# Optimization experiments

Measured on AMD Instinct MI355X. Metric: run time of the kernel, lower is better.

The kernel has to match this reference:

```python
"""Hybrid chunk-causal encoder trunk: DEPTH layers of
  x += W_o( sum_b sigmoid(gate_b(n(x))) * P_b(mixer_b(n(x))) ),  x += SwiGLU(n(x))
with three parallel token mixers fed by one combined input projection:
  A: Griffin RG-LRU recurrent branch (causal conv4 + real-gated linear recurrence, GeLU gate)
  B: gMLP spatial gating over 128-position groups (causal lower-triangular per channel group)
  C: differential attention (QK-norm, shared T5 relative bias, block-causal 64-frame chunk mask)
Input x: (BATCH, SEQ, D_MODEL) float32. Output: (BATCH, SEQ, D_MODEL).
"""
import math
import jax, jax.numpy as jnp
from jax import lax
import numpy as np

D_MODEL = 1024
BATCH = 2
SEQ = 16384
DEPTH = 4

CHUNK = 64
Q_BLOCK = 128
LRU_WIDTH = 256
LRU_HEADS = 4
LRU_HEAD_DIM = LRU_WIDTH // LRU_HEADS
CONV_WIDTH = 4
LRU_C = 8.0
SG_WIDTH = 256
SG_GROUPS = 4
SG_GROUP_DIM = SG_WIDTH // SG_GROUPS
SG_LEN = 128
ATTN_HEADS = 4
ATTN_QK_DIM = 64
ATTN_V_DIM = 2 * ATTN_QK_DIM
ATTN_QK_TOTAL = ATTN_HEADS * 2 * ATTN_QK_DIM
ATTN_WIDTH = ATTN_HEADS * ATTN_V_DIM
N_BUCKETS = 32
MAX_DISTANCE = 2048
N_BRANCH = 3
FFN_HIDDEN = -(-8 * D_MODEL // (3 * 256)) * 256
EPS = 1e-6

_IN_SIZES = (LRU_WIDTH, LRU_WIDTH, SG_WIDTH, SG_WIDTH, ATTN_QK_TOTAL, ATTN_QK_TOTAL, ATTN_WIDTH, N_BRANCH * D_MODEL)
IN_COLS = sum(_IN_SIZES)
IN_SPLITS = tuple(int(s) for s in np.cumsum(_IN_SIZES)[:-1])


def rms_norm(x, g):
    x32 = x.astype(jnp.float32)
    y = x32 * lax.rsqrt(jnp.mean(x32 * x32, axis=-1, keepdims=True) + EPS)
    return (y * g.astype(jnp.float32)).astype(x.dtype)


def layer_norm(x, g, b):
    x32 = x.astype(jnp.float32)
    mu = jnp.mean(x32, axis=-1, keepdims=True)
    var = jnp.mean(jnp.square(x32 - mu), axis=-1, keepdims=True)
    y = (x32 - mu) * lax.rsqrt(var + EPS)
    return (y * g.astype(jnp.float32) + b.astype(jnp.float32)).astype(x.dtype)


def rglru_branch(xa, ga, conv_w, conv_b, wa, ba, wi, bi, lam):
    B, S, _ = xa.shape
    xp = jnp.pad(xa, ((0, 0), (CONV_WIDTH - 1, 0), (0, 0)))
    xc = conv_b
    for tap in range(CONV_WIDTH):
        xc = xc + xp[:, tap:tap + S] * conv_w[tap]
    xh = xc.reshape(B, S, LRU_HEADS, LRU_HEAD_DIM)
    r = jax.nn.sigmoid(jnp.einsum('bshi,hij->bshj', xh, wa).reshape(B, S, LRU_WIDTH) + ba)
    i = jax.nn.sigmoid(jnp.einsum('bshi,hij->bshj', xh, wi).reshape(B, S, LRU_WIDTH) + bi)
    log_a = (-LRU_C * jax.nn.softplus(-lam.astype(jnp.float32))) * r.astype(jnp.float32)
    a = jnp.exp(log_a)
    mult = jnp.sqrt(-jnp.expm1(2.0 * log_a))
    bterm = mult * (i * xc).astype(jnp.float32)

    def combine(left, right):
        a1, b1 = left
        a2, b2 = right
        return a1 * a2, a2 * b1 + b2

    _, h = lax.associative_scan(combine, (a, bterm), axis=1)
    return h.astype(xa.dtype) * jax.nn.gelu(ga)


def spatial_gating_branch(u, v, ln_g, ln_b, w_s, b_s):
    B, S, _ = v.shape
    vn = layer_norm(v, ln_g, ln_b)
    vb = vn.reshape(B, S // SG_LEN, SG_LEN, SG_GROUPS, SG_GROUP_DIM)
    causal = jnp.tril(jnp.ones((SG_LEN, SG_LEN), dtype=bool))
    ws = jnp.where(causal, w_s, jnp.zeros_like(w_s))
    mixed = jnp.einsum('gts,bnsgc->bntgc', ws, vb) + b_s.T[None, None, :, :, None]
    return u * mixed.reshape(B, S, SG_WIDTH)


def t5_bucket(rel):
    half = N_BUCKETS // 2
    max_exact = half // 2
    ret = jnp.where(rel > 0, half, 0)
    n = jnp.abs(rel)
    nf = jnp.maximum(n, 1).astype(jnp.float32)
    large = max_exact + (jnp.log(nf / max_exact) / math.log(MAX_DISTANCE / max_exact)
                         * (half - max_exact)).astype(jnp.int32)
    large = jnp.minimum(large, half - 1)
    return ret + jnp.where(n < max_exact, n, large)


def diff_attention_branch(q, k, v, q_g, k_g, lq1, lk1, lq2, lk2, sub_g, rel_bias, lam_init):
    B, S, _ = q.shape
    H, dk = ATTN_HEADS, ATTN_QK_DIM
    q = rms_norm(q.reshape(B, S, H, 2, dk), q_g) * (dk ** -0.5)
    k = rms_norm(k.reshape(B, S, H, 2, dk), k_g)
    v = v.reshape(B, S, H, ATTN_V_DIM)
    f32 = jnp.float32
    lam = (jnp.exp(jnp.sum(lq1.astype(f32) * lk1.astype(f32)))
           - jnp.exp(jnp.sum(lq2.astype(f32) * lk2.astype(f32))) + lam_init)
    nb = S // Q_BLOCK
    qb = q.reshape(B, nb, Q_BLOCK, H, 2, dk).transpose(1, 0, 2, 3, 4, 5)
    k_pos = jnp.arange(S, dtype=jnp.int32)
    k_chunk = k_pos // CHUNK

    def block(args):
        qi, blk = args
        q_pos = blk * Q_BLOCK + jnp.arange(Q_BLOCK, dtype=jnp.int32)
        bias = rel_bias[t5_bucket(k_pos[None, :] - q_pos[:, None])]
        allowed = k_chunk[None, :] <= (q_pos // CHUNK)[:, None]
        s = (jnp.einsum('bqhcd,bkhcd->bhcqk', qi, k).astype(f32)
             + bias.transpose(2, 0, 1)[None, :, None].astype(f32))
        s = jnp.where(allowed, s, -jnp.inf)
        p = jax.nn.softmax(s, axis=-1)
        attn = p[:, :, 0] - lam * p[:, :, 1]
        return jnp.einsum('bhqk,bkhe->bqhe', attn.astype(v.dtype), v)

    o = lax.map(block, (qb, jnp.arange(nb, dtype=jnp.int32)))
    o = o.transpose(1, 0, 2, 3, 4).reshape(B, S, H, ATTN_V_DIM)
    o = rms_norm(o, sub_g) * (1.0 - lam_init)
    return o.reshape(B, S, ATTN_WIDTH)


def setup_inputs(seed: int = 0) -> dict:
    key = jax.random.key(seed)
    ks = iter(jax.random.split(key, 40))
    f32 = jnp.float32

    def nrm(shape, scale):
        return jax.random.normal(next(ks), shape, f32) * scale

    def gain(shape):
        return 1.0 + nrm(shape, 0.02)

    L, D = DEPTH, D_MODEL
    u = jax.random.uniform(next(ks), (L, LRU_WIDTH), f32, 0.9, 0.999)
    s = u ** (1.0 / LRU_C)
    lru_lambda = jnp.log(s) - jnp.log1p(-s)
    return {
        "x": nrm((BATCH, SEQ, D), 1.0),
        "ln1_g": gain((L, D)),
        "w_in": nrm((L, D, IN_COLS), D ** -0.5),
        "b_gate": nrm((L, N_BRANCH * D), 0.01),
        "conv_w": nrm((L, CONV_WIDTH, LRU_WIDTH), CONV_WIDTH ** -0.5),
        "conv_b": nrm((L, LRU_WIDTH), 0.01),
        "lru_wa": nrm((L, LRU_HEADS, LRU_HEAD_DIM, LRU_HEAD_DIM), LRU_HEAD_DIM ** -0.5),
        "lru_ba": nrm((L, LRU_WIDTH), 0.01),
        "lru_wi": nrm((L, LRU_HEADS, LRU_HEAD_DIM, LRU_HEAD_DIM), LRU_HEAD_DIM ** -0.5),
        "lru_bi": nrm((L, LRU_WIDTH), 0.01),
        "lru_lambda": lru_lambda,
        "sg_ln_g": gain((L, SG_WIDTH)),
        "sg_ln_b": nrm((L, SG_WIDTH), 0.01),
        "sg_w": nrm((L, SG_GROUPS, SG_LEN, SG_LEN), SG_LEN ** -0.5),
        "sg_b": 1.0 + nrm((L, SG_GROUPS, SG_LEN), 0.01),
        "q_norm_g": gain((L, ATTN_QK_DIM)),
        "k_norm_g": gain((L, ATTN_QK_DIM)),
        "lambda_q1": nrm((L, ATTN_QK_DIM), 0.1),
        "lambda_k1": nrm((L, ATTN_QK_DIM), 0.1),
        "lambda_q2": nrm((L, ATTN_QK_DIM), 0.1),
        "lambda_k2": nrm((L, ATTN_QK_DIM), 0.1),
        "subln_g": gain((L, ATTN_V_DIM)),
        "rel_bias": nrm((N_BUCKETS, ATTN_HEADS), 0.5),
        "w_pa": nrm((L, LRU_WIDTH, D), LRU_WIDTH ** -0.5),
        "w_pb": nrm((L, SG_WIDTH, D), SG_WIDTH ** -0.5),
        "w_pc": nrm((L, ATTN_WIDTH, D), ATTN_WIDTH ** -0.5),
        "w_o": nrm((L, D, D), D ** -0.5),
        "ln2_g": gain((L, D)),
        "w_ff_gate": nrm((L, D, FFN_HIDDEN), D ** -0.5),
        "w_ff_up": nrm((L, D, FFN_HIDDEN), D ** -0.5),
        "w_ff_down": nrm((L, FFN_HIDDEN, D), FFN_HIDDEN ** -0.5),
    }


def reference(x, ln1_g, w_in, b_gate, conv_w, conv_b, lru_wa, lru_ba, lru_wi, lru_bi, lru_lambda,
              sg_ln_g, sg_ln_b, sg_w, sg_b, q_norm_g, k_norm_g, lambda_q1, lambda_k1, lambda_q2,
              lambda_k2, subln_g, rel_bias, w_pa, w_pb, w_pc, w_o, ln2_g, w_ff_gate, w_ff_up,
              w_ff_down):
    B, S, D = x.shape
    for l in range(DEPTH):
        lam_init = 0.8 - 0.6 * math.exp(-0.3 * l)
        h = rms_norm(x, ln1_g[l])
        proj = h @ w_in[l]
        xa, ga, u, v, q, k, vv, gates = jnp.split(proj, IN_SPLITS, axis=-1)
        ya = rglru_branch(xa, ga, conv_w[l], conv_b[l], lru_wa[l], lru_ba[l], lru_wi[l], lru_bi[l],
                          lru_lambda[l])
        yb = spatial_gating_branch(u, v, sg_ln_g[l], sg_ln_b[l], sg_w[l], sg_b[l])
        yc = diff_attention_branch(q, k, vv, q_norm_g[l], k_norm_g[l], lambda_q1[l], lambda_k1[l],
                                   lambda_q2[l], lambda_k2[l], subln_g[l], rel_bias, lam_init)
        g = jax.nn.sigmoid(gates + b_gate[l]).reshape(B, S, N_BRANCH, D)
        merged = (g[:, :, 0] * (ya @ w_pa[l]) + g[:, :, 1] * (yb @ w_pb[l])
                  + g[:, :, 2] * (yc @ w_pc[l]))
        x = x + merged @ w_o[l]
        h2 = rms_norm(x, ln2_g[l])
        x = x + (jax.nn.silu(h2 @ w_ff_gate[l]) * (h2 @ w_ff_up[l])) @ w_ff_down[l]
    return x
```

## Files before the change

kernel.hip:

```cpp
#include <hip/hip_runtime.h>
#include <hip/hip_cooperative_groups.h>
#include <hip/hip_bf16.h>
#include <cstdio>
#include <cstdint>
#include <cmath>
namespace cg = cooperative_groups;
namespace pg8 {
#define PG8_LAS __attribute__((address_space(3)))
typedef unsigned short bf16_t;
typedef short bf16x8 __attribute__((ext_vector_type(8)));
typedef float f32x4 __attribute__((ext_vector_type(4)));
typedef unsigned u32x4 __attribute__((ext_vector_type(4)));
constexpr int BM = 256, BK = 64, HALF = 128, HTB = HALF * BK * 2  , STAGE_BYTES = 8 * HTB, NXCD = 8, WGM = 8;

__host__ __device__ __forceinline__ int lds_byte(int r, int c) { const int st = (r >> 4) * 2 + (c >> 5), rr = r & 15, cc = c & 31, ob = rr * 64 + cc * 2; return st * 1024 + (ob ^ (((ob >> 9) & 1) << 5)); }
__host__ __device__ __forceinline__ void stage_rc(int b, int& R, int& C) { const int st = b / 1024, sb = b % 1024, swz = sb ^ (((sb >> 9) & 1) << 5); R = (st >> 1) * 16 + swz / 64; C = (st & 1) * 32 + (swz % 64) / 2; }
__host__ __device__ __forceinline__ int perm32(int rho) { const int n = rho >> 4, i = rho & 15; return 8 * (i >> 2) + 4 * n + (i & 3); }

struct Unit { int pm, pn; };
struct Gemm { const bf16_t* A; const bf16_t* Bt; int M, N, K, lda; };

struct StaticOrder {
    int nM, nN, nwg, G, c;
    __host__ __device__ void init(int M, int N, int G_, int c_) { nM = M / BM; nN = N / BM; nwg = nM * nN; G = G_; c = c_; }
// ... 378 lines not shown
__device__ __forceinline__ void convert_small(bf16_t* sm, int tid, int bid, int G) {
    for (int idx = bid * 512 + tid; idx < NL * SMALL_PER_LAYER; idx += G * 512) {
        const int l = idx / SMALL_PER_LAYER, e = idx % SMALL_PER_LAYER; float v;
        if (e < 32768) { const int e2 = e & 16383, hd = e2 >> 12, o = (e2 >> 6) & 63, i = e2 & 63; const float* src = (e < 16384) ? kin(6) : kin(8); v = src[(size_t)((l * 4 + hd) * 64 + i) * 64 + o]; }
        else { const int e2 = e - 32768, t = (e2 >> 7) & 127, s = e2 & 127; v = (s <= t) ? kin(13)[(size_t)l * 65536 + e2] : 0.f; }
        sm[idx] = f2bf(v);
    }
}
__device__ __forceinline__ void x_pass(const float* x, bf16_t* xb, float* ssq, int lane, int gw, int NGW) {
    for (int m = gw; m < MT; m += NGW) {
        const f32x4* xr = (const f32x4*)(x + (size_t)m * DM) + lane; u32x2* o = (u32x2*)(xb + (size_t)m * DM) + lane; float ss = 0.f;
#pragma unroll
        for (int j = 0; j < 4; ++j) { const f32x4 v = xr[64 * j]; ss += (v[0] * v[0] + v[1] * v[1]) + (v[2] * v[2] + v[3] * v[3]); u32x2 w; w.x = pk2(v[0], v[1]); w.y = pk2(v[2], v[3]); o[64 * j] = w; }
        ss = wave_sum(ss, lane);
        if (lane < 16) ssq[(size_t)m * 16 + lane] = (lane == 0) ? ss : 0.f;
    }
}
__device__ __forceinline__ void qk_norm(bf16_t* proj, bf16_t* outp, int opitch, const float* qg, const float* kg, int lane, int gw, int NGW) {
    const int d0 = (lane * 8) & 63; float gq[8], gk[8];
#pragma unroll
    for (int e = 0; e < 8; ++e) { gq[e] = qg[d0 + e] * (0.125f * LOG2E); gk[e] = kg[d0 + e]; }
    for (int m = gw; m < MT; m += NGW) {
        bf16_t* base = proj + (size_t)m * PJ + 1024;
#pragma unroll
        for (int i = 0; i < 2; ++i) { const u32x4* p = (const u32x4*)(base + (lane + 64 * i) * 8); const u32x4 v = *p; u32x4* po = (u32x4*)(outp + (size_t)m * opitch + (lane + 64 * i) * 8);
            float f[8] = {bflo(v.x), bfhi(v.x), bflo(v.y), bfhi(v.y), bflo(v.z), bfhi(v.z), bflo(v.w), bfhi(v.w)};
            float ss = 0.f;
#pragma unroll
            for (int e = 0; e < 8; ++e) ss += f[e] * f[e];
            ss += shx(ss, 1, lane); ss += shx(ss, 2, lane); ss += shx(ss, 4, lane);
            const float rs = __builtin_amdgcn_rsqf(ss * (1.f / 64.f) + EPS);
#pragma unroll
            for (int e = 0; e < 8; ++e) f[e] *= rs * (i == 0 ? gq[e] : gk[e]);
            u32x4 w; w.x = pk2(f[0], f[1]); w.y = pk2(f[2], f[3]); w.z = pk2(f[4], f[5]); w.w = pk2(f[6], f[7]); *po = w; }
    }
}

constexpr int LRU_XA = 0, LRU_XP = 528, LRU_CW = 35392;
struct LruP { const float *cw, *cb, *ba, *bi, *lam; const bf16_t *waT, *wiT; };
template <bool FINAL> __device__ __forceinline__ void lru_unit(LAS unsigned char* lds, bf16_t* proj, bf16_t* outp, int opitch, float* agg, const LruP& P, int b, int chunk, int tid) {
    const int lane = tid & 63, r = lane & 31, h = lane >> 5, w = __builtin_amdgcn_readfirstlane(tid >> 6), hd = w >> 1, cbk = w & 1;
    const size_t Rb = (size_t)b * SEQ; const int t0 = chunk * 64;
    for (int c = tid; c < 67 * 32; c += 512) { const int j = c >> 5, cc = c & 31, tok = t0 - 3 + j; u32x4 v = {0u, 0u, 0u, 0u};
        if (tok >= 0) v = *(const u32x4*)(proj + (Rb + tok) * PJ + cc * 8);
        *(LAS u32x4*)(lds + LRU_XA + j * LRU_XP + cc * 16) = v; }
    LAS float* CWl = (LAS float*)(lds + LRU_CW);
    for (int i = tid; i < 1280; i += 512) CWl[i] = (i < 1024) ? P.cw[i] : P.cb[i - 1024];
    __syncthreads();
    const int oc = hd * 64 + cbk * 32 + r;
    float Hc = 0.f;
    if (FINAL) {
        const int mid = chunk >> 1, lo = h ? mid : 0, hi2 = h ? chunk : mid; float PA = 1.f, PH = 0.f;
        const f32x2* ap = (const f32x2*)agg + ((size_t)b * 256) * 256 + oc;
#pragma unroll 4
        for (int j = lo; j < hi2; ++j) { const f32x2 q = ap[(size_t)j * 256]; PH = q.x * PH + q.y; PA *= q.x; }
        const float oPA = shx(PA, 32, lane), oPH = shx(PH, 32, lane);
        Hc = h ? (PA * oPH + PH) : (oPA * PH + oPH);
        asm volatile("" : "+v"(Hc));
    }
    const float cw0 = CWl[oc], cw1 = CWl[256 + oc], cw2 = CWl[512 + oc], cw3 = CWl[768 + oc], cbv = CWl[1024 + oc];
    const float bav = P.ba[oc], biv = P.bi[oc], elam = __builtin_amdgcn_exp2f(-P.lam[oc] * LOG2E), cl = -8.f * ((elam < 0.03f) ? elam * (1.f - elam * (0.5f - elam * (0.33333334f - elam * 0.25f))) : __builtin_amdgcn_logf(1.f + elam) * 0.6931471805599453f);
    float av[2][16], bv[2][16];
#pragma unroll
    for (int rb = 0; rb < 2; ++rb) { f32x16 acca = (f32x16){}, acci = (f32x16){};
#pragma unroll
        for (int ks = 0; ks < 4; ++ks) { const int ci0 = hd * 64 + 16 * ks + 8 * h;
            const bf16x8 waf = *(const bf16x8*)(P.waT + (size_t)oc * 64 + 16 * ks + 8 * h), wif = *(const bf16x8*)(P.wiT + (size_t)oc * 64 + 16 * ks + 8 * h);
            const f32x4 c0 = *(const LAS f32x4*)(CWl + 1024 + ci0), c1 = *(const LAS f32x4*)(CWl + 1024 + ci0 + 4);
            float xc[8] = {c0[0], c0[1], c0[2], c0[3], c1[0], c1[1], c1[2], c1[3]};
#pragma unroll
            for (int tap = 0; tap < 4; ++tap) { const u32x4 xv = *(const LAS u32x4*)(lds + LRU_XA + (32 * rb + r + tap) * LRU_XP + ci0 * 2);
                const f32x4 w0 = *(const LAS f32x4*)(CWl + tap * 256 + ci0), w1 = *(const LAS f32x4*)(CWl + tap * 256 + ci0 + 4);
                xc[0] += w0[0] * bflo(xv.x); xc[1] += w0[1] * bfhi(xv.x); xc[2] += w0[2] * bflo(xv.y); xc[3] += w0[3] * bfhi(xv.y);
                xc[4] += w1[0] * bflo(xv.z); xc[5] += w1[1] * bfhi(xv.z); xc[6] += w1[2] * bflo(xv.w); xc[7] += w1[3] * bfhi(xv.w); }
            const bf16x8 af = pack8(xc[0], xc[1], xc[2], xc[3], xc[4], xc[5], xc[6], xc[7]);
            acca = MFMA32(af, waf, acca); acci = MFMA32(af, wif, acci); }
#pragma unroll
        for (int i = 0; i < 16; ++i) { const int tok = 32 * rb + crow(i, h);
            const LAS bf16_t* xp = (const LAS bf16_t*)(lds + LRU_XA + tok * LRU_XP + oc * 2);
            const float xc = cbv + cw0 * bf2f(xp[0]) + cw1 * bf2f(xp[LRU_XP / 2]) + cw2 * bf2f(xp[LRU_XP]) + cw3 * bf2f(xp[3 * LRU_XP / 2]);
            const float rg = fsigmoid(acca[i] + bav), ig = fsigmoid(acci[i] + biv), la = cl * rg;
            const float x2 = 2.f * la;
            const float em1 = (x2 > -0.03f) ? x2 * (1.f + x2 * (0.5f + x2 * (0.16666667f + x2 * 0.041666668f))) : (__builtin_amdgcn_exp2f(x2 * LOG2E) - 1.f);
            av[rb][i] = __builtin_amdgcn_exp2f(la * LOG2E); bv[rb][i] = __builtin_amdgcn_sqrtf(-em1) * ig * xc; }
#pragma unroll
        for (int i = 0; i < 16; ++i) asm volatile("" : "+v"(av[rb][i]), "+v"(bv[rb][i]));
    }
    float Ag[8], Bg[8];
#pragma unroll
    for (int k = 0; k < 8; ++k) { const int rb = k >> 2, i0 = 4 * (k & 3);
        Ag[k] = (av[rb][i0] * av[rb][i0 + 1]) * (av[rb][i0 + 2] * av[rb][i0 + 3]);
        Bg[k] = ((bv[rb][i0] * av[rb][i0 + 1] + bv[rb][i0 + 1]) * av[rb][i0 + 2] + bv[rb][i0 + 2]) * av[rb][i0 + 3] + bv[rb][i0 + 3]; }
    float myin[8]; float Pp = 1.f;
#pragma unroll
    for (int k = 0; k < 8; ++k) { const float pA = shx(Ag[k], 32, lane), pB = shx(Bg[k], 32, lane);
        const float A0 = h ? pA : Ag[k], B0 = h ? pB : Bg[k], A1 = h ? Ag[k] : pA, B1 = h ? Bg[k] : pB;
        const float in0 = Hc; Hc = A0 * Hc + B0; const float in1 = Hc; Hc = A1 * Hc + B1; myin[k] = h ? in1 : in0; Pp *= A0 * A1; }
    if (!FINAL) { if (h == 0) { f32x2 q; q.x = Pp; q.y = Hc; ((f32x2*)agg)[((size_t)b * 256 + chunk) * 256 + oc] = q; } }
    else {
#pragma unroll
        for (int k = 0; k < 8; ++k) { const int rb = k >> 2, i0 = 4 * (k & 3); float hh = myin[k];
#pragma unroll
            for (int j = 0; j < 4; ++j) { hh = av[rb][i0 + j] * hh + bv[rb][i0 + j]; const int tok = 32 * rb + 8 * (k & 3) + 4 * h + j;
                const bf16_t* gp = proj + (Rb + t0 + tok) * PJ + 256 + oc; const float ga = bf2f(*gp); bf16_t* go = outp + (Rb + t0 + tok) * opitch + oc;
                const float z = 1.5957691216057308f * (ga + 0.044715f * ga * ga * ga);
                *go = f2bf(hh * ga * fsigmoid(z)); }
            asm volatile("" ::: "memory"); }
    }
    __syncthreads();
}

constexpr int SG_VP = 272;
struct SgP { const float *lng, *lnb, *sgb; const bf16_t* sgw; };
__device__ __forceinline__ void sg_unit(LAS unsigned char* lds, bf16_t* proj, bf16_t* outp, int opitch, const SgP& P, int n, int tid) {
    const int lane = tid & 63, r = lane & 31, h = lane >> 5, w = __builtin_amdgcn_readfirstlane(tid >> 6);
    const size_t R0 = (size_t)n * 128;
    { const f32x4 g4 = *(const f32x4*)(P.lng + lane * 4), b4 = *(const f32x4*)(P.lnb + lane * 4);
      for (int rr = 0; rr < 16; ++rr) { const int t = w * 16 + rr; const u32x2 raw = *(const u32x2*)(proj + (R0 + t) * PJ + 768 + lane * 4);
        float v[4] = {bflo(raw.x), bfhi(raw.x), bflo(raw.y), bfhi(raw.y)};
        const float mean = wave_sum((v[0] + v[1]) + (v[2] + v[3]), lane) * (1.f / 256.f);
#pragma unroll
        for (int e = 0; e < 4; ++e) v[e] -= mean;
        const float var = wave_sum((v[0] * v[0] + v[1] * v[1]) + (v[2] * v[2] + v[3] * v[3]), lane) * (1.f / 256.f);
        const float rs = __builtin_amdgcn_rsqf(var + EPS);
#pragma unroll
        for (int e = 0; e < 4; ++e) *(LAS bf16_t*)(lds + (lane * 4 + e) * SG_VP + t * 2) = f2bf(v[e] * rs * g4[e] + b4[e]); } }
    __syncthreads();
    const int g = w >> 1, cbk = w & 1, c = g * 64 + cbk * 32 + r;
#pragma unroll
    for (int tb = 0; tb < 4; ++tb) { f32x16 acc = (f32x16){};
        const bf16_t* wp = P.sgw + (size_t)(g * 128 + 32 * tb + r) * 128 + 8 * h;
#pragma unroll
        for (int ks = 0; ks < 2 * tb + 2; ++ks) { const bf16x8 af = *(const bf16x8*)(wp + 16 * ks); const bf16x8 bfr = *(const LAS bf16x8*)(lds + c * SG_VP + (16 * ks + 8 * h) * 2); acc = MFMA32(af, bfr, acc); }
#pragma unroll
        for (int i = 0; i < 16; ++i) { const int t = 32 * tb + crow(i, h); const bf16_t* up = proj + (R0 + t) * PJ + 512 + c; outp[(R0 + t) * opitch + c] = f2bf(bf2f(*up) * (acc[i] + P.sgb[g * 128 + t])); } }
    __syncthreads();
}

constexpr int AT_SLOT = 16384, AT_K = 0, AT_V = 4 * AT_SLOT, AT_TAB = 131072 + 1024;
__device__ __forceinline__ void glds16(const void* gsrc, unsigned lds_dst) {
    unsigned keep;
    asm volatile("s_mov_b32 %0, m0\n\ts_mov_b32 m0, %2\n\ts_nop 0\n\tglobal_load_lds_dwordx4 %1, off\n\ts_mov_b32 m0, %0" : "=&s"(keep) : "v"(gsrc), "s"(lds_dst) : "memory");
}
__device__ __forceinline__ void at_qk(f32x16& p0, f32x16& p1, const LAS unsigned char* lk, const int (&koff)[4], const bf16x8 (&qf)[4]) {
    const f32x16 z = (f32x16){};
#pragma unroll
    for (int ks = 0; ks < 4; ++ks) { const bf16x8 a0 = *(const LAS bf16x8*)(lk + koff[ks]), a1 = *(const LAS bf16x8*)(lk + koff[ks] + 8192);
        p0 = MFMA32(a0, qf[ks], ks == 0 ? z : p0); p1 = MFMA32(a1, qf[ks], ks == 0 ? z : p1); }
}
__device__ __forceinline__ void at_bias(f32x16& p0, f32x16& p1, const LAS float* tb) {
#pragma unroll
    for (int i = 0; i < 16; ++i) { const int kk = (i & 3) + 8 * (i >> 2); p0[i] += tb[kk]; p1[i] += tb[32 + kk]; }
}
template <bool DOQK, int VAR> __device__ __forceinline__ void at_fused(f32x16& pn0, f32x16& pn1, f32x16& pc0, f32x16& pc1, f32x16 (&o)[4], float& lsum,
                                         const LAS unsigned char* lk, const LAS unsigned char* lv, const int (&koff)[4], const int (&voff)[4], const bf16x8 (&qf)[4]) {
    constexpr int PD = 4, NF = PD + 1;
    bf16x8 fr[NF], pf[4];
#define AT_FRAG(g) ((VAR == 4) ? qf[(g) & 3] : (((g) < 8) ? *(const LAS bf16x8*)(lk + koff[(g) >> 1] + ((g) & 1) * 8192) : *(const LAS bf16x8*)(lv + voff[((g) - 8) >> 2] + (((g) - 8) & 3) * 4096)))
#define AT_EX2(x) ((VAR == 1) ? (x) : __builtin_amdgcn_exp2f(x))
#define AT_EXP(e) do { if ((e) < 16) { pc0[(e)] = AT_EX2(pc0[(e)]); s0 += pc0[(e)]; } else { pc1[(e) - 16] = AT_EX2(pc1[(e) - 16]); s1 += pc1[(e) - 16]; } } while (0)
#pragma unroll
    for (int g = 0; g < PD; ++g) { if (DOQK || g >= 8) fr[g % NF] = AT_FRAG(g); else fr[g % NF] = (bf16x8){}; }
    float s0 = 0.f, s1 = 0.f;
    const f32x16 z = (f32x16){};
#pragma unroll
    for (int g = 0; g < 24; ++g) {
        if (g + PD < 24 && (DOQK || g + PD >= 8)) fr[(g + PD) % NF] = AT_FRAG(g + PD);
        if (g < 8) { const int ks = g >> 1;
            if (!DOQK || VAR == 2) {} else if (g & 1) pn1 = MFMA32(fr[g % NF], qf[ks], ks == 0 ? z : pn1); else pn0 = MFMA32(fr[g % NF], qf[ks], ks == 0 ? z : pn0);
        } else if (VAR != 2) { const int sp = (g - 8) >> 2, db = (g - 8) & 3; o[db] = MFMA32(fr[g % NF], pf[sp], o[db]); }
        else { const int sp = (g - 8) >> 2; asm volatile("" :: "v"(fr[g % NF]), "v"(pf[sp])); }
        if (g < 16) { AT_EXP(2 * g); AT_EXP(2 * g + 1); asm volatile("" : "+v"(s0), "+v"(s1)); }
        if (g == 3) pf[0] = pack8(pc0[0], pc0[1], pc0[2], pc0[3], pc0[4], pc0[5], pc0[6], pc0[7]);
        if (g == 7) pf[1] = pack8(pc0[8], pc0[9], pc0[10], pc0[11], pc0[12], pc0[13], pc0[14], pc0[15]);
        if (g == 11) pf[2] = pack8(pc1[0], pc1[1], pc1[2], pc1[3], pc1[4], pc1[5], pc1[6], pc1[7]);
        if (g == 15) pf[3] = pack8(pc1[8], pc1[9], pc1[10], pc1[11], pc1[12], pc1[13], pc1[14], pc1[15]);
        __builtin_amdgcn_sched_barrier(0);
    }
    lsum += s0 + s1;
#undef AT_FRAG
#undef AT_EXP
#undef AT_EX2
}
template <int VAR> __device__ __forceinline__ void attn_unit(LAS unsigned char* lds, const bf16_t* proj, const bf16_t* vt, bf16_t* outp, int opitch, int b, int hd, int qb, float lam, float osc, const float* relb, const float* subg, int tid_in) {
    int tid = tid_in; asm volatile("" : "+v"(tid));
    const int lane = tid & 63, r = lane & 31, h = lane >> 5, w = __builtin_amdgcn_readfirstlane(tid >> 6), mp = w >> 2, rs = w & 3;
    LAS float* tab = (LAS float*)(lds + AT_TAB);
    const size_t Rb = (size_t)b * SEQ, R0 = Rb + (size_t)qb * 128;
    const int NT = 2 * qb + 2;
    const bool deep = NT >= 8;
    const int rk0 = 8 * w + (lane >> 4), rk1 = rk0 + 4, rv0 = 16 * w + (lane >> 3), rv1 = rv0 + 8;
    const bf16_t* ks0 = proj + (Rb + rk0) * PJ + 1536 + hd * 128 + (((lane & 15) ^ (rk0 & 15)) * 8);
    const bf16_t* ks1 = proj + (Rb + rk1) * PJ + 1536 + hd * 128 + (((lane & 15) ^ (rk1 & 15)) * 8);
    const bf16_t* vs0 = vt + ((size_t)((b * 4 + hd) * 128 + rv0)) * SEQ + (((lane & 7) ^ ((rv0 >> 1) & 7)) * 8);
    const bf16_t* vs1 = vt + ((size_t)((b * 4 + hd) * 128 + rv1)) * SEQ + (((lane & 7) ^ ((rv1 >> 1) & 7)) * 8);
    const unsigned ldsb = (unsigned)(uintptr_t)lds, kd = ldsb + AT_K + w * 2048, vd = ldsb + AT_V + w * 2048;
#define AT_ISSUE_K(j) do { const unsigned d_ = (unsigned)__builtin_amdgcn_readfirstlane(kd + ((j) & 3) * AT_SLOT); if (VAR != 3) { glds16(ks0 + (size_t)(j) * 64 * PJ, d_); glds16(ks1 + (size_t)(j) * 64 * PJ, d_ + 1024u); } } while (0)
#define AT_ISSUE_V(j) do { const unsigned d_ = (unsigned)__builtin_amdgcn_readfirstlane(vd + ((j) & 3) * AT_SLOT); if (VAR != 3) { glds16(vs0 + (j) * 64, d_); glds16(vs1 + (j) * 64, d_ + 1024u); } } while (0)
#define AT_WAITBAR(N) asm volatile("s_waitcnt vmcnt(" #N ") lgkmcnt(0)\n\ts_barrier" ::: "memory")
    AT_ISSUE_K(0); AT_ISSUE_K(1); AT_ISSUE_V(0);
    if (2 < NT) AT_ISSUE_K(2);
    AT_ISSUE_V(1);
    if (3 < NT) AT_ISSUE_K(3);
    if (2 < NT) AT_ISSUE_V(2);
    { const float cfar = relb[15 * 4 + hd];
      if (tid < 64) tab[1216 + tid] = -INFINITY;
      for (int idx = tid; idx < 1216; idx += 512) { const int rel = idx - 1151, n = rel < 0 ? -rel : rel; int bk = (n < 8) ? n : (5 + (31 - __builtin_clz(n))); bk = bk > 15 ? 15 : bk; if (rel > 0) bk += 16; tab[idx] = (relb[bk * 4 + hd] - cfar) * LOG2E; } }
    bf16x8 qf[4];
    { const bf16_t* qp = proj + (R0 + 32 * rs + r) * PJ + 1024 + hd * 128 + mp * 64 + 8 * h;
#pragma unroll
      for (int ks = 0; ks < 4; ++ks) qf[ks] = *(const bf16x8*)(qp + 16 * ks); }
    int koff[4], voff[4];
    { const int kx = (mp * 8 + h) ^ (r & 15), vx = h ^ ((r >> 1) & 7);
#pragma unroll
      for (int i = 0; i < 4; ++i) { koff[i] = r * 256 + ((kx ^ (2 * i)) << 4); voff[i] = r * 128 + ((vx ^ (2 * i)) << 4); } }
    if (deep) AT_WAITBAR(8); else AT_WAITBAR(0);
    f32x16 o[4]; o[0] = (f32x16){}; o[1] = (f32x16){}; o[2] = (f32x16){}; o[3] = (f32x16){};
    float lsum = 0.f;
    const int qpos = qb * 128 + 32 * rs + r;
    const LAS float* tb0 = tab + (1151 + 4 * h - qpos);
    f32x16 pa0, pa1, pb0, pb1;
    pb0 = (f32x16){}; pb1 = (f32x16){};
    at_qk(pa0, pa1, lds + AT_K, koff, qf);
    if (1088 > qb * 128) at_bias(pa0, pa1, tb0);
    asm volatile("s_waitcnt lgkmcnt(0)\n\ts_barrier" ::: "memory");
#define AT_STEP(t, C0, C1, N0, N1) do { \
        if ((t) + 4 < NT) AT_ISSUE_K((t) + 4); \
        if ((t) + 3 < NT) AT_ISSUE_V((t) + 3); \
        at_fused<true, VAR>(N0, N1, C0, C1, o, lsum, lds + AT_K + (((t) + 1) & 3) * AT_SLOT, lds + AT_V + ((t) & 3) * AT_SLOT, koff, voff, qf); \
        if (((t) + 1) * 64 + 1088 > qb * 128) at_bias(N0, N1, (rs < 2 && (t) + 2 == NT) ? (const LAS float*)(tab + 1216) : tb0 + ((t) + 1) * 64); \
        if ((t) + 4 < NT) AT_WAITBAR(8); else AT_WAITBAR(0); } while (0)
    for (int t = 0; t + 2 < NT; t += 2) {
        AT_STEP(t, pa0, pa1, pb0, pb1);
        AT_STEP(t + 1, pb0, pb1, pa0, pa1);
    }
    AT_STEP(NT - 2, pa0, pa1, pb0, pb1);
    at_fused<false, VAR>(pa0, pa1, pb0, pb1, o, lsum, lds + AT_K, lds + AT_V + ((NT - 1) & 3) * AT_SLOT, koff, voff, qf);
    __syncthreads();
#undef AT_STEP
#undef AT_ISSUE_K
#undef AT_ISSUE_V
#undef AT_WAITBAR
    int lane_e = tid & 63; asm volatile("" : "+v"(lane_e));
    lsum += shx(lsum, 32, lane_e);
    const float inv = __builtin_amdgcn_rcpf(lsum);
    LAS float* ex = (LAS float*)lds;
    if (mp == 1) {
#pragma unroll
        for (int db = 0; db < 4; ++db)
#pragma unroll
            for (int i = 0; i < 16; ++i) ex[((rs * 4 + db) * 16 + i) * 64 + lane_e] = o[db][i] * inv;
    }
    __syncthreads();
    if (mp == 0) {
        float ss = 0.f;
#pragma unroll
        for (int db = 0; db < 4; ++db)
#pragma unroll
            for (int i = 0; i < 16; ++i) { const float v = o[db][i] * inv - lam * ex[((rs * 4 + db) * 16 + i) * 64 + lane_e]; o[db][i] = v; ss += v * v; }
        ss += shx(ss, 32, lane_e);
        const float rsn = __builtin_amdgcn_rsqf(ss * (1.f / 128.f) + EPS) * osc;
        const int r_e = lane_e & 31, h_e = lane_e >> 5; bf16_t* op = outp + (R0 + 32 * rs + r_e) * opitch + hd * 128;
#pragma unroll
        for (int db = 0; db < 4; ++db)
#pragma unroll
            for (int i4 = 0; i4 < 4; ++i4) { const int d = 32 * db + 8 * i4 + 4 * h_e; const f32x4 g4 = *(const f32x4*)(subg + d);
                u32x2 wv; wv.x = pk2(o[db][4 * i4] * rsn * g4[0], o[db][4 * i4 + 1] * rsn * g4[1]); wv.y = pk2(o[db][4 * i4 + 2] * rsn * g4[2], o[db][4 * i4 + 3] * rsn * g4[3]);
                *(u32x2*)(op + d) = wv; }
    }
    __syncthreads();
}

__global__ void __launch_bounds__(512, 2) mega_fwd(Args a) {
    extern __shared__ __attribute__((aligned(16))) unsigned char lds_raw[];
    cg::grid_group grid = cg::this_grid();
    LAS unsigned char* lds = (LAS unsigned char*)lds_raw;
    const int G = gridDim.x, bid = blockIdx.x;
    const int wave = __builtin_amdgcn_readfirstlane(threadIdx.x >> 6);
#define IS_T0(v) bool v; { int l_; asm volatile("v_mbcnt_lo_u32_b32 %0, -1, 0\n\tv_mbcnt_hi_u32_b32 %0, -1, %0" : "=v"(l_)); v = (wave == 0) && (l_ == 0); }
    { IS_T0(t0_); if (t0_) { ((LAS unsigned*)(lds + MISC_OFF))[8] = 0u; ((LAS unsigned*)(lds + MISC_OFF))[9] = 0u; } __syncthreads();
      (void)xcd_barrier_post((unsigned*)kin(32) + CW_BAR, (volatile LAS unsigned*)(lds + MISC_OFF) + 8, t0_); }
#define GRID_BAR() do { XcdBarrier b_; b_.bar = (unsigned*)kin(32) + CW_BAR; b_.x = xb_xcc_id(); b_.st = (volatile LAS unsigned*)(lds + MISC_OFF) + 8; IS_T0(t0_); xcd_barrier(b_, t0_); } while (0)
#define PH_BEGIN int tid, bidp = bid, Gp = G; { int l_; asm volatile("v_mbcnt_lo_u32_b32 %0, -1, 0\n\tv_mbcnt_hi_u32_b32 %0, -1, %0" : "=v"(l_)); asm volatile("" : "+s"(bidp), "+s"(Gp)); tid = wave * 64 + l_; }
#define WSB(off) ((unsigned char*)kin(32) + (off))
#define ssqA ((float*)WSB(WS_SSQA))
#define ssqB ((float*)WSB(WS_SSQB))
#define agg ((float*)WSB(WS_AGG))
#define sm ((bf16_t*)WSB(WS_SMALL))
#define xb ((bf16_t*)WSB(WS_XB))
#define merged ((bf16_t*)WSB(WS_XB))
#define proj ((bf16_t*)WSB(WS_PROJ))
#define xb2 ((bf16_t*)WSB(WS_PROJ))
#define vt ((bf16_t*)WSB(WS_VT))
#define gates ((bf16_t*)WSB(WS_GATES))
#define hid ((bf16_t*)WSB(WS_GATES))
#define out ((float*)kin(31))
#define ws WSB(0)

    { PH_BEGIN; convert_layer(0, ws + WS_W0, (LAS float*)lds, tid, bidp, Gp);
      convert_small(sm, tid, bidp, Gp);
      x_pass(kin(0), xb, ssqA, tid & 63, bidp * 8 + wave, Gp * 8); }
    grid.sync();

    for (int l = 0; l < NL; ++l) {
#define WL(off) (ws + WS_W0 + (size_t)(l & 1) * WS_WSZ + (off))
#ifndef NO_A
        {
            PH_BEGIN;
            pg8::Gemm g{xb, (const bf16_t*)WL(W_IN), MT, INC, DM, DM}; pg8::StaticOrder S; S.init(MT, INC, Gp, bidp);
            pg8::EpiInProj E{proj, vt, gates, ssqA, kin(3) + l * 3072};
            pg8::gemm_phase<pg8::EpiInProj, pg8::StaticOrder, true, true>(lds, g, S, E, tid);
#ifdef PROBE_A
            pg8::gemm_phase<pg8::EpiInProj, pg8::StaticOrder, true, true>(lds, g, S, E, tid);
#endif
        }
#endif
        GRID_BAR();
        {
            PH_BEGIN; const int lane = tid & 63, gw = bidp * 8 + wave, NGW = Gp * 8;
            const bf16_t* sml = sm + (size_t)l * SMALL_PER_LAYER;
#if defined(PROBE_B) && PROBE_B == 3
            { LruP LP{kin(4) + l * 1024, kin(5) + l * 256, kin(7) + l * 256, kin(9) + l * 256, kin(10) + l * 256, sml, sml + 16384};
              for (int u = bidp; u < 512; u += Gp) lru_unit<false>(lds, proj, proj, PJ, agg, LP, u >> 8, u & 255, tid); }
            if (l + 1 < NL) convert_layer(l + 1, ws + WS_W0 + (size_t)((l + 1) & 1) * WS_WSZ, (LAS float*)lds, tid, bidp, Gp);
#elif defined(PROBE_B)
#if PROBE_B == 1
            qk_norm(proj, xb, 1024, kin(15) + l * 64, kin(16) + l * 64, lane, gw, NGW);
#endif
            { LruP LP{kin(4) + l * 1024, kin(5) + l * 256, kin(7) + l * 256, kin(9) + l * 256, kin(10) + l * 256, sml, sml + 16384};
              for (int u = bidp; u < 512; u += Gp) lru_unit<false>(lds, proj, proj, PJ, agg, LP, u >> 8, u & 255, tid); }
            { SgP SP{kin(11) + l * 256, kin(12) + l * 256, kin(14) + l * 512, sml + 32768};
              for (int u = bidp; u < 256; u += Gp) sg_unit(lds, proj, xb, 1024, SP, u, tid); }
#if PROBE_B == 1
            if (l + 1 < NL) convert_layer(l + 1, ws + WS_W0 + (size_t)((l + 1) & 1) * WS_WSZ, (LAS float*)lds, tid, bidp, Gp);
#endif
#endif
            qk_norm(proj, proj + 1024, PJ, kin(15) + l * 64, kin(16) + l * 64, lane, gw, NGW);
            { LruP LP{kin(4) + l * 1024, kin(5) + l * 256, kin(7) + l * 256, kin(9) + l * 256, kin(10) + l * 256, sml, sml + 16384};
              for (int u = bidp; u < 512; u += Gp) lru_unit<false>(lds, proj, proj, PJ, agg, LP, u >> 8, u & 255, tid); }
            { SgP SP{kin(11) + l * 256, kin(12) + l * 256, kin(14) + l * 512, sml + 32768};
              for (int u = bidp; u < 256; u += Gp) sg_unit(lds, proj, proj + 512, PJ, SP, u, tid); }
            if (l + 1 < NL) convert_layer(l + 1, ws + WS_W0 + (size_t)((l + 1) & 1) * WS_WSZ, (LAS float*)lds, tid, bidp, Gp);
        }
        GRID_BAR();
        {
            PH_BEGIN; const int lane = tid & 63;
            float d1 = kin(17)[l * 64 + lane] * kin(18)[l * 64 + lane], d2 = kin(19)[l * 64 + lane] * kin(20)[l * 64 + lane];
            d1 = wave_sum(d1, lane); d2 = wave_sum(d2, lane);
            const float lam_init = 0.8f - 0.6f * __builtin_amdgcn_exp2f(-0.3f * LOG2E * (float)l);
            const float lam = __builtin_amdgcn_exp2f(d1 * LOG2E) - __builtin_amdgcn_exp2f(d2 * LOG2E) + lam_init;
            const float* relb = kin(22); const float* subg = kin(21) + l * 128;
#ifndef NO_ATT
#ifdef PROBE_ATT
            if (Gp == 256) {
                const int vcu = (bidp % 8) * 32 + bidp / 8, bh = vcu >> 5, s = vcu & 31;
#define ATT_OUT xb, 1024
                for (int i = 0; i < 4; ++i) { const int qb = (i == 0) ? 127 - s : (i == 1) ? 95 - s : (i == 2) ? 32 + s : s; attn_unit<PROBE_ATT>(lds, proj, vt, ATT_OUT, bh >> 2, bh & 3, qb, lam, 1.f - lam_init, relb, subg, tid); }
#undef ATT_OUT
            }
#endif
#define ATT_OUT proj + 1024, PJ
            if (Gp == 256) {
                const int vcu = (bidp % 8) * 32 + bidp / 8, bh = vcu >> 5, s = vcu & 31;
                for (int i = 0; i < 4; ++i) { const int qb = (i == 0) ? 127 - s : (i == 1) ? 95 - s : (i == 2) ? 32 + s : s; attn_unit<0>(lds, proj, vt, ATT_OUT, bh >> 2, bh & 3, qb, lam, 1.f - lam_init, relb, subg, tid); }
            } else {
                for (int u = bidp; u < 1024; u += Gp) attn_unit<0>(lds, proj, vt, ATT_OUT, u >> 9, (u >> 7) & 3, u & 127, lam, 1.f - lam_init, relb, subg, tid);
            }
#endif
            { const bf16_t* sml = sm + (size_t)l * SMALL_PER_LAYER;
              LruP LP{kin(4) + l * 1024, kin(5) + l * 256, kin(7) + l * 256, kin(9) + l * 256, kin(10) + l * 256, sml, sml + 16384};
#if defined(PROBE_B) && PROBE_B != 3
              for (int u = bidp; u < 512; u += Gp) lru_unit<true>(lds, proj, xb, 1024, agg, LP, u >> 8, u & 255, tid);
#endif
              for (int u = bidp; u < 512; u += Gp) lru_unit<true>(lds, proj, proj + 256, PJ, agg, LP, u >> 8, u & 255, tid); }
        }
        GRID_BAR();
#ifndef NO_C1
        { PH_BEGIN; pg8::StaticOrder S; S.init(MT, DM, Gp, bidp); pg8::Gemm g{proj + 256, (const bf16_t*)WL(W_PA), MT, DM, 256, PJ}; pg8::EpiMerge<0> E{gates, merged}; pg8::gemm_phase<pg8::EpiMerge<0>, pg8::StaticOrder, true, true>(lds, g, S, E, tid); }
        { PH_BEGIN; pg8::StaticOrder S; S.init(MT, DM, Gp, bidp); pg8::Gemm g{proj + 512, (const bf16_t*)WL(W_PB), MT, DM, 256, PJ}; pg8::EpiMerge<1> E{gates, merged}; pg8::gemm_phase<pg8::EpiMerge<1>, pg8::StaticOrder, true, true>(lds, g, S, E, tid); }
        { PH_BEGIN; pg8::StaticOrder S; S.init(MT, DM, Gp, bidp); pg8::Gemm g{proj + 1024, (const bf16_t*)WL(W_PC), MT, DM, 512, PJ}; pg8::EpiMerge<2> E{gates, merged}; pg8::gemm_phase<pg8::EpiMerge<2>, pg8::StaticOrder, true, true>(lds, g, S, E, tid); }
#ifdef PROBE_C1
        { PH_BEGIN; pg8::StaticOrder S; S.init(MT, DM, Gp, bidp); pg8::Gemm g{proj + 256, (const bf16_t*)WL(W_PA), MT, DM, 256, PJ}; pg8::EpiMerge<0> E{gates, merged}; pg8::gemm_phase<pg8::EpiMerge<0>, pg8::StaticOrder, true, true>(lds, g, S, E, tid); }
        { PH_BEGIN; pg8::StaticOrder S; S.init(MT, DM, Gp, bidp); pg8::Gemm g{proj + 512, (const bf16_t*)WL(W_PB), MT, DM, 256, PJ}; pg8::EpiMerge<1> E{gates, merged}; pg8::gemm_phase<pg8::EpiMerge<1>, pg8::StaticOrder, true, true>(lds, g, S, E, tid); }
        { PH_BEGIN; pg8::StaticOrder S; S.init(MT, DM, Gp, bidp); pg8::Gemm g{proj + 1024, (const bf16_t*)WL(W_PC), MT, DM, 512, PJ}; pg8::EpiMerge<2> E{gates, merged}; pg8::gemm_phase<pg8::EpiMerge<2>, pg8::StaticOrder, true, true>(lds, g, S, E, tid); }
#endif
#endif
        GRID_BAR();
#ifndef NO_C2
        {
            PH_BEGIN;
// ... 73 lines not shown
```

Measured before the change: 9.899 ms.

## Deepen attention software pipeline so PV uses previous tile's probabilities

Restructures the attention inner loop into a three-stage software pipeline: QK for tile t+1, exp of tile t, and PV of tile t-1 now run in the same fused step, with the packed bf16 probabilities carried across steps in double-buffered registers. The exp work is spread evenly over all 24 MFMA slots instead of the first 16, which decouples the softmax exponentials from the PV MFMAs that consume them. V prefetch distance and slot indexing are adjusted to match the new lag, and a prologue and epilogue handle the pipeline fill and drain. This costs extra registers for the second probability buffer and adds one more fused call at the end.

New measurement: 9.768 ms. Within noise of the previous version (-1.3%).

```diff
diff --git a/kernel.hip b/kernel.hip
--- a/kernel.hip
+++ b/kernel.hip
@@ -554,33 +554,38 @@
 #pragma unroll
     for (int i = 0; i < 16; ++i) { const int kk = (i & 3) + 8 * (i >> 2); p0[i] += tb[kk]; p1[i] += tb[32 + kk]; }
 }
-template <bool DOQK, int VAR> __device__ __forceinline__ void at_fused(f32x16& pn0, f32x16& pn1, f32x16& pc0, f32x16& pc1, f32x16 (&o)[4], float& lsum,
+template <bool DOQK, bool DOEXP, bool DOPV, int VAR> __device__ __forceinline__ void at_fused(f32x16& pn0, f32x16& pn1, f32x16& pc0, f32x16& pc1, bf16x8 (&pfc)[4], const bf16x8 (&pfp)[4], f32x16 (&o)[4], float& lsum,
                                          const LAS unsigned char* lk, const LAS unsigned char* lv, const int (&koff)[4], const int (&voff)[4], const bf16x8 (&qf)[4]) {
     constexpr int PD = 4, NF = PD + 1;
-    bf16x8 fr[NF], pf[4];
-#define AT_FRAG(g) ((VAR == 4) ? qf[(g) & 3] : (((g) < 8) ? *(const LAS bf16x8*)(lk + koff[(g) >> 1] + ((g) & 1) * 8192) : *(const LAS bf16x8*)(lv + voff[((g) - 8) >> 2] + (((g) - 8) & 3) * 4096)))
+    bf16x8 fr[NF];
+#define AT_NEED(g) (((g) < 8) ? DOQK : DOPV)
+#define AT_FRAG(g) (((g) < 8) ? *(const LAS bf16x8*)(lk + koff[(g) >> 1] + ((g) & 1) * 8192) : *(const LAS bf16x8*)(lv + voff[((g) - 8) >> 2] + (((g) - 8) & 3) * 4096))
 #define AT_EX2(x) ((VAR == 1) ? (x) : __builtin_amdgcn_exp2f(x))
 #define AT_EXP(e) do { if ((e) < 16) { pc0[(e)] = AT_EX2(pc0[(e)]); s0 += pc0[(e)]; } else { pc1[(e) - 16] = AT_EX2(pc1[(e) - 16]); s1 += pc1[(e) - 16]; } } while (0)
 #pragma unroll
-    for (int g = 0; g < PD; ++g) { if (DOQK || g >= 8) fr[g % NF] = AT_FRAG(g); else fr[g % NF] = (bf16x8){}; }
+    for (int g = 0; g < PD; ++g) { if (AT_NEED(g)) fr[g % NF] = AT_FRAG(g); else fr[g % NF] = (bf16x8){}; }
     float s0 = 0.f, s1 = 0.f;
     const f32x16 z = (f32x16){};
 #pragma unroll
     for (int g = 0; g < 24; ++g) {
-        if (g + PD < 24 && (DOQK || g + PD >= 8)) fr[(g + PD) % NF] = AT_FRAG(g + PD);
+        if (g + PD < 24 && AT_NEED(g + PD)) fr[(g + PD) % NF] = AT_FRAG(g + PD);
         if (g < 8) { const int ks = g >> 1;
             if (!DOQK || VAR == 2) {} else if (g & 1) pn1 = MFMA32(fr[g % NF], qf[ks], ks == 0 ? z : pn1); else pn0 = MFMA32(fr[g % NF], qf[ks], ks == 0 ? z : pn0);
-        } else if (VAR != 2) { const int sp = (g - 8) >> 2, db = (g - 8) & 3; o[db] = MFMA32(fr[g % NF], pf[sp], o[db]); }
-        else { const int sp = (g - 8) >> 2; asm volatile("" :: "v"(fr[g % NF]), "v"(pf[sp])); }
-        if (g < 16) { AT_EXP(2 * g); AT_EXP(2 * g + 1); asm volatile("" : "+v"(s0), "+v"(s1)); }
-        if (g == 3) pf[0] = pack8(pc0[0], pc0[1], pc0[2], pc0[3], pc0[4], pc0[5], pc0[6], pc0[7]);
-        if (g == 7) pf[1] = pack8(pc0[8], pc0[9], pc0[10], pc0[11], pc0[12], pc0[13], pc0[14], pc0[15]);
-        if (g == 11) pf[2] = pack8(pc1[0], pc1[1], pc1[2], pc1[3], pc1[4], pc1[5], pc1[6], pc1[7]);
-        if (g == 15) pf[3] = pack8(pc1[8], pc1[9], pc1[10], pc1[11], pc1[12], pc1[13], pc1[14], pc1[15]);
+        } else if (DOPV && VAR != 2) { const int sp = (g - 8) >> 2, db = (g - 8) & 3; o[db] = MFMA32(fr[g % NF], pfp[sp], o[db]); }
+        if (DOEXP) {
+            const int e0 = g + (g + 2) / 3, e1 = (g + 1) + (g + 3) / 3;
+#pragma unroll
+            for (int e = e0; e < e1; ++e) AT_EXP(e);
+            asm volatile("" : "+v"(s0), "+v"(s1));
+            if (g == 6) pfc[0] = pack8(pc0[0], pc0[1], pc0[2], pc0[3], pc0[4], pc0[5], pc0[6], pc0[7]);
+            if (g == 12) pfc[1] = pack8(pc0[8], pc0[9], pc0[10], pc0[11], pc0[12], pc0[13], pc0[14], pc0[15]);
+            if (g == 18) pfc[2] = pack8(pc1[0], pc1[1], pc1[2], pc1[3], pc1[4], pc1[5], pc1[6], pc1[7]);
+        }
         __builtin_amdgcn_sched_barrier(0);
     }
-    lsum += s0 + s1;
+    if (DOEXP) { pfc[3] = pack8(pc1[8], pc1[9], pc1[10], pc1[11], pc1[12], pc1[13], pc1[14], pc1[15]); lsum += s0 + s1; }
 #undef AT_FRAG
+#undef AT_NEED
 #undef AT_EXP
 #undef AT_EX2
 }
@@ -600,11 +605,11 @@
 #define AT_ISSUE_K(j) do { const unsigned d_ = (unsigned)__builtin_amdgcn_readfirstlane(kd + ((j) & 3) * AT_SLOT); if (VAR != 3) { glds16(ks0 + (size_t)(j) * 64 * PJ, d_); glds16(ks1 + (size_t)(j) * 64 * PJ, d_ + 1024u); } } while (0)
 #define AT_ISSUE_V(j) do { const unsigned d_ = (unsigned)__builtin_amdgcn_readfirstlane(vd + ((j) & 3) * AT_SLOT); if (VAR != 3) { glds16(vs0 + (j) * 64, d_); glds16(vs1 + (j) * 64, d_ + 1024u); } } while (0)
 #define AT_WAITBAR(N) asm volatile("s_waitcnt vmcnt(" #N ") lgkmcnt(0)\n\ts_barrier" ::: "memory")
-    AT_ISSUE_K(0); AT_ISSUE_K(1); AT_ISSUE_V(0);
+    AT_ISSUE_K(0); AT_ISSUE_K(1);
     if (2 < NT) AT_ISSUE_K(2);
+    AT_ISSUE_V(0);
+    if (3 < NT) AT_ISSUE_K(3);
     AT_ISSUE_V(1);
-    if (3 < NT) AT_ISSUE_K(3);
-    if (2 < NT) AT_ISSUE_V(2);
     { const float cfar = relb[15 * 4 + hd];
       if (tid < 64) tab[1216 + tid] = -INFINITY;
       for (int idx = tid; idx < 1216; idx += 512) { const int rel = idx - 1151, n = rel < 0 ? -rel : rel; int bk = (n < 8) ? n : (5 + (31 - __builtin_clz(n))); bk = bk > 15 ? 15 : bk; if (rel > 0) bk += 16; tab[idx] = (relb[bk * 4 + hd] - cfar) * LOG2E; } }
@@ -621,23 +626,26 @@
     float lsum = 0.f;
     const int qpos = qb * 128 + 32 * rs + r;
     const LAS float* tb0 = tab + (1151 + 4 * h - qpos);
-    f32x16 pa0, pa1, pb0, pb1;
+    f32x16 pa0, pa1, pb0, pb1; bf16x8 pfA[4], pfB[4];
     pb0 = (f32x16){}; pb1 = (f32x16){};
+#pragma unroll
+    for (int i = 0; i < 4; ++i) { pfA[i] = (bf16x8){}; pfB[i] = (bf16x8){}; }
     at_qk(pa0, pa1, lds + AT_K, koff, qf);
     if (1088 > qb * 128) at_bias(pa0, pa1, tb0);
     asm volatile("s_waitcnt lgkmcnt(0)\n\ts_barrier" ::: "memory");
-#define AT_STEP(t, C0, C1, N0, N1) do { \
+#define AT_STEP(t, C0, C1, N0, N1, PC, PP, DOPV) do { \
         if ((t) + 4 < NT) AT_ISSUE_K((t) + 4); \
-        if ((t) + 3 < NT) AT_ISSUE_V((t) + 3); \
-        at_fused<true, VAR>(N0, N1, C0, C1, o, lsum, lds + AT_K + (((t) + 1) & 3) * AT_SLOT, lds + AT_V + ((t) & 3) * AT_SLOT, koff, voff, qf); \
+        if ((t) + 2 < NT) AT_ISSUE_V((t) + 2); \
+        at_fused<true, true, DOPV, VAR>(N0, N1, C0, C1, PC, PP, o, lsum, lds + AT_K + (((t) + 1) & 3) * AT_SLOT, lds + AT_V + (((t) + 3) & 3) * AT_SLOT, koff, voff, qf); \
         if (((t) + 1) * 64 + 1088 > qb * 128) at_bias(N0, N1, (rs < 2 && (t) + 2 == NT) ? (const LAS float*)(tab + 1216) : tb0 + ((t) + 1) * 64); \
         if ((t) + 4 < NT) AT_WAITBAR(8); else AT_WAITBAR(0); } while (0)
-    for (int t = 0; t + 2 < NT; t += 2) {
-        AT_STEP(t, pa0, pa1, pb0, pb1);
-        AT_STEP(t + 1, pb0, pb1, pa0, pa1);
-    }
-    AT_STEP(NT - 2, pa0, pa1, pb0, pb1);
-    at_fused<false, VAR>(pa0, pa1, pb0, pb1, o, lsum, lds + AT_K, lds + AT_V + ((NT - 1) & 3) * AT_SLOT, koff, voff, qf);
+    AT_STEP(0, pa0, pa1, pb0, pb1, pfA, pfB, false);
+    for (int t = 1; t + 1 < NT; t += 2) {
+        AT_STEP(t, pb0, pb1, pa0, pa1, pfB, pfA, true);
+        AT_STEP(t + 1, pa0, pa1, pb0, pb1, pfA, pfB, true);
+    }
+    at_fused<false, true, true, VAR>(pa0, pa1, pb0, pb1, pfB, pfA, o, lsum, lds + AT_K, lds + AT_V + ((NT - 2) & 3) * AT_SLOT, koff, voff, qf);
+    at_fused<false, false, true, VAR>(pa0, pa1, pb0, pb1, pfA, pfB, o, lsum, lds + AT_K, lds + AT_V + ((NT - 1) & 3) * AT_SLOT, koff, voff, qf);
     __syncthreads();
 #undef AT_STEP
 #undef AT_ISSUE_K
```
